# Kernel optimization log

Measured on AMD Instinct MI355X. Metric: run time of the kernel, lower is better.

Reference implementation:

```python
"""Hybrid interleaved decoder trunk: 4 layers cycling through three token mixers.

Layer i uses token mixer (i mod 3) alone: 0 = multi-head latent attention
(low-rank compressed q / kv, decoupled rotary key), 1 = short gated convolution
mixer, 2 = differential attention with ALiBi. Every layer is followed by a
conv-gated MLP. Every sub-layer is sandwich-normalised: RMSNorm before it and
RMSNorm on its output before the residual add. 16 learned meta tokens are
prepended before layer 0 and dropped at the end. All mixing is causal.

Inputs: x (BATCH, SEQ, D_MODEL) float32 plus the stacked per-layer parameters.
Output: (BATCH, SEQ, D_MODEL).
"""
import math
import jax, jax.numpy as jnp
from jax import lax

D_MODEL = 1024
BATCH = 8
SEQ = 4096
DEPTH = 4

N_MIXERS = 3
N_A = (DEPTH + 2) // 3
N_B = (DEPTH + 1) // 3
N_C = DEPTH // 3
N_META = 16
Q_BLOCK = 128
EPS = 1e-6

MLA_HEADS = 16
MLA_Q_RANK = 256
MLA_KV_RANK = 128
MLA_NOPE = 64
MLA_ROPE = 32
MLA_V = 64
ROPE_THETA = 10000.0

SC_WIDTH = 3

DIFF_HEADS = 8
DIFF_HEAD_DIM = D_MODEL // DIFF_HEADS // 2
LAMBDA_INIT_SCALE = 0.1

D_FF = 2816
FFN_CONV_WIDTH = 3


def rms_norm(x, g):
    xf = x.astype(jnp.float32)
    y = xf * lax.rsqrt(jnp.mean(xf * xf, axis=-1, keepdims=True) + EPS)
    return (y * g.astype(jnp.float32)).astype(x.dtype)


def causal_dwconv(h, w):
    """Depthwise causal conv over positions. h: (B, L, C), w: (K, C); w[K-1] taps position t."""
    K = w.shape[0]
    L = h.shape[1]
    hp = jnp.pad(h, ((0, 0), (K - 1, 0), (0, 0)))
    y = w[K - 1] * hp[:, K - 1:K - 1 + L]
    for j in range(K - 1):
        y = y + w[j] * hp[:, j:j + L]
    return y


def rope_tables(L, dtype):
    inv_freq = ROPE_THETA ** (-jnp.arange(0, MLA_ROPE, 2, dtype=jnp.float32) / MLA_ROPE)
    ang = jnp.arange(L, dtype=jnp.float32)[:, None] * inv_freq[None, :]
    return jnp.cos(ang).astype(dtype), jnp.sin(ang).astype(dtype)


def apply_rope(x, cos, sin):
    x1, x2 = jnp.split(x, 2, axis=-1)
    return jnp.concatenate([x1 * cos - x2 * sin, x2 * cos + x1 * sin], axis=-1)


def alibi_slopes(n_heads):
    return 2.0 ** (-8.0 * jnp.arange(1, n_heads + 1, dtype=jnp.float32) / n_heads)


def sweep_causal_queries(block_fn, q):
    """q: (B, L, ...), L = N_META + n * Q_BLOCK. The meta tokens form their own
    leading partial query block; the real positions are swept in Q_BLOCK blocks.
    block_fn(q_blk, q_pos) -> (B, Tq, ...)."""
    B, L = q.shape[0], q.shape[1]
    n_blk = (L - N_META) // Q_BLOCK
    pos = jnp.arange(L, dtype=jnp.int32)
    out_meta = block_fn(q[:, :N_META], pos[:N_META])
    q_rest = jnp.moveaxis(q[:, N_META:].reshape(B, n_blk, Q_BLOCK, *q.shape[2:]), 1, 0)
    pos_rest = pos[N_META:].reshape(n_blk, Q_BLOCK)
    out_rest = lax.map(lambda a: block_fn(a[0], a[1]), (q_rest, pos_rest))
    out_rest = jnp.moveaxis(out_rest, 0, 1).reshape(B, L - N_META, *out_rest.shape[3:])
    return jnp.concatenate([out_meta, out_rest], axis=1)


def mla_mixer(h, w_in, g_q, g_kv, w_uq, w_ukv, w_o, cos, sin):
    B, L, _ = h.shape
    c = h @ w_in
    c_q, c_kv, k_r = jnp.split(c, [MLA_Q_RANK, MLA_Q_RANK + MLA_KV_RANK], axis=-1)
    q = (rms_norm(c_q, g_q) @ w_uq).reshape(B, L, MLA_HEADS, MLA_NOPE + MLA_ROPE)
    kv = (rms_norm(c_kv, g_kv) @ w_ukv).reshape(B, L, MLA_HEADS, MLA_NOPE + MLA_V)
    q_nope, q_rope = jnp.split(q, [MLA_NOPE], axis=-1)
    k_nope, v = jnp.split(kv, [MLA_NOPE], axis=-1)
    q = jnp.concatenate([q_nope, apply_rope(q_rope, cos[:, None, :], sin[:, None, :])], axis=-1)
    k_rope = apply_rope(k_r, cos, sin)
    k = jnp.concatenate(
        [k_nope, jnp.broadcast_to(k_rope[:, :, None, :], (B, L, MLA_HEADS, MLA_ROPE))], axis=-1)
    scale = (MLA_NOPE + MLA_ROPE) ** -0.5
    k_pos = jnp.arange(L, dtype=jnp.int32)

    def block(qb, q_pos):
        s = jnp.einsum('bqhd,bkhd->bhqk', qb, k).astype(jnp.float32) * scale
        s = jnp.where(k_pos[None, :] <= q_pos[:, None], s, -jnp.inf)
        p = jax.nn.softmax(s, axis=-1).astype(v.dtype)
        return jnp.einsum('bhqk,bkhd->bqhd', p, v)

    o = sweep_causal_queries(block, q)
    return o.reshape(B, L, MLA_HEADS * MLA_V) @ w_o


def short_conv_mixer(h, w_in, w_conv, w_out):
    gate_b, gate_c, u = jnp.split(h @ w_in, 3, axis=-1)
    return (gate_b * causal_dwconv(gate_c * u, w_conv)) @ w_out


def diff_attn_mixer(h, w_in, lq1, lk1, lq2, lk2, g_sub, w_o, lambda_init):
    B, L, _ = h.shape
    H, d = DIFF_HEADS, DIFF_HEAD_DIM
    q, k, v = jnp.split(h @ w_in, 3, axis=-1)
    q = q.reshape(B, L, H, 2, d)
    k = k.reshape(B, L, H, 2, d)
    v = v.reshape(B, L, H, 2 * d)
    f32 = jnp.float32
    lam = (jnp.exp(jnp.sum(lq1.astype(f32) * lk1.astype(f32)))
           - jnp.exp(jnp.sum(lq2.astype(f32) * lk2.astype(f32))) + lambda_init)
    slopes = alibi_slopes(H)
    k_pos = jnp.arange(L, dtype=jnp.int32)
    scale = d ** -0.5

    def block(qb, q_pos):
        s = jnp.einsum('bqhmd,bkhmd->bhmqk', qb, k).astype(f32) * scale
        dist = (q_pos[:, None] - k_pos[None, :]).astype(f32)
        s = s - slopes[None, :, None, None, None] * dist
        s = jnp.where(k_pos[None, :] <= q_pos[:, None], s, -jnp.inf)
        p = jax.nn.softmax(s, axis=-1)
        a = (p[:, :, 0] - lam * p[:, :, 1]).astype(v.dtype)
        return jnp.einsum('bhqk,bkhe->bqhe', a, v)

    o = sweep_causal_queries(block, q)
    o = rms_norm(o, g_sub) * (1.0 - lambda_init)
    return o.reshape(B, L, H * 2 * d) @ w_o


def conv_glu_ffn(h, w_up, w_conv, w_down):
    g, u = jnp.split(causal_dwconv(h @ w_up, w_conv), 2, axis=-1)
    return (jax.nn.silu(g) * u) @ w_down


def setup_inputs(seed: int = 0) -> dict:
    key = jax.random.key(seed)
    ks = jax.random.split(key, 23)
    f32 = jnp.float32

    def nrm(k, shape, scale):
        return jax.random.normal(k, shape, f32) * scale

    def gain(k, shape):
        return 1.0 + 0.1 * jax.random.normal(k, shape, f32)

    D, F = D_MODEL, D_FF
    Hd = DIFF_HEADS * 2 * DIFF_HEAD_DIM
    return {
        "x": nrm(ks[0], (BATCH, SEQ, D), 1.0),
        "meta_tokens": nrm(ks[1], (N_META, D), 1.0),
        "norms": gain(ks[2], (DEPTH, 4, D)),
        "mla_w_in": nrm(ks[3], (N_A, D, MLA_Q_RANK + MLA_KV_RANK + MLA_ROPE), D ** -0.5),
        "mla_norm_q": gain(ks[4], (N_A, MLA_Q_RANK)),
        "mla_norm_kv": gain(ks[5], (N_A, MLA_KV_RANK)),
        "mla_w_uq": nrm(ks[6], (N_A, MLA_Q_RANK, MLA_HEADS * (MLA_NOPE + MLA_ROPE)), MLA_Q_RANK ** -0.5),
        "mla_w_ukv": nrm(ks[7], (N_A, MLA_KV_RANK, MLA_HEADS * (MLA_NOPE + MLA_V)), MLA_KV_RANK ** -0.5),
        "mla_w_o": nrm(ks[8], (N_A, MLA_HEADS * MLA_V, D), (MLA_HEADS * MLA_V) ** -0.5),
        "sc_w_in": nrm(ks[9], (N_B, D, 3 * D), D ** -0.5),
        "sc_conv": nrm(ks[10], (N_B, SC_WIDTH, D), SC_WIDTH ** -0.5),
        "sc_w_out": nrm(ks[11], (N_B, D, D), D ** -0.5),
        "diff_w_in": nrm(ks[12], (N_C, D, 3 * Hd), D ** -0.5),
        "diff_lambda_q1": nrm(ks[13], (N_C, DIFF_HEAD_DIM), LAMBDA_INIT_SCALE),
        "diff_lambda_k1": nrm(ks[14], (N_C, DIFF_HEAD_DIM), LAMBDA_INIT_SCALE),
        "diff_lambda_q2": nrm(ks[15], (N_C, DIFF_HEAD_DIM), LAMBDA_INIT_SCALE),
        "diff_lambda_k2": nrm(ks[16], (N_C, DIFF_HEAD_DIM), LAMBDA_INIT_SCALE),
        "diff_subln": gain(ks[17], (N_C, 2 * DIFF_HEAD_DIM)),
        "diff_w_o": nrm(ks[18], (N_C, Hd, D), Hd ** -0.5),
        "ffn_w_up": nrm(ks[19], (DEPTH, D, 2 * F), D ** -0.5),
        "ffn_conv": nrm(ks[20], (DEPTH, FFN_CONV_WIDTH, 2 * F), FFN_CONV_WIDTH ** -0.5),
        "ffn_w_down": nrm(ks[21], (DEPTH, F, D), F ** -0.5),
    }


def reference(x, meta_tokens, norms, mla_w_in, mla_norm_q, mla_norm_kv, mla_w_uq, mla_w_ukv,
              mla_w_o, sc_w_in, sc_conv, sc_w_out, diff_w_in, diff_lambda_q1, diff_lambda_k1,
              diff_lambda_q2, diff_lambda_k2, diff_subln, diff_w_o, ffn_w_up, ffn_conv, ffn_w_down):
    B = x.shape[0]
    meta = jnp.broadcast_to(meta_tokens[None].astype(x.dtype), (B, N_META, D_MODEL))
    h = jnp.concatenate([meta, x], axis=1)
    L = h.shape[1]
    cos, sin = rope_tables(L, x.dtype)
    for i in range(DEPTH):
        kind, j = i % N_MIXERS, i // N_MIXERS
        hn = rms_norm(h, norms[i, 0])
        if kind == 0:
            m = mla_mixer(hn, mla_w_in[j], mla_norm_q[j], mla_norm_kv[j], mla_w_uq[j],
                          mla_w_ukv[j], mla_w_o[j], cos, sin)
        elif kind == 1:
            m = short_conv_mixer(hn, sc_w_in[j], sc_conv[j], sc_w_out[j])
        else:
            lambda_init = 0.8 - 0.6 * math.exp(-0.3 * i)
            m = diff_attn_mixer(hn, diff_w_in[j], diff_lambda_q1[j], diff_lambda_k1[j],
                                diff_lambda_q2[j], diff_lambda_k2[j], diff_subln[j],
                                diff_w_o[j], lambda_init)
        h = h + rms_norm(m, norms[i, 1])
        f = conv_glu_ffn(rms_norm(h, norms[i, 2]), ffn_w_up[i], ffn_conv[i], ffn_w_down[i])
        h = h + rms_norm(f, norms[i, 3])
    return h[:, N_META:]
```

## Files before the change

### kernel.hip

```cpp
#include <hip/hip_runtime.h>
#include <hip/hip_cooperative_groups.h>
#include <cstdio>
#include <cstdint>
namespace cg = cooperative_groups;

#ifndef MK_MULTI
#define MK_MULTI 0
#endif

namespace pg8 {
#define PG8_LAS __attribute__((address_space(3)))
typedef unsigned short bf16_t;
typedef short bf16x8 __attribute__((ext_vector_type(8)));
typedef float f32x4 __attribute__((ext_vector_type(4)));
typedef unsigned u32x4 __attribute__((ext_vector_type(4)));
typedef unsigned u32x2 __attribute__((ext_vector_type(2)));
constexpr int BM = 256, BK = 64, HALF = 128, HTB = HALF * BK * 2  , STAGE_BYTES = 8 * HTB, NXCD = 8, WGM = 8;

__host__ __device__ __forceinline__ int lds_byte(int r, int c) { const int st = (r >> 4) * 2 + (c >> 5), rr = r & 15, cc = c & 31, ob = rr * 64 + cc * 2; return st * 1024 + (ob ^ (((ob >> 9) & 1) << 5)); }
__host__ __device__ __forceinline__ void stage_rc(int b, int& R, int& C) { const int st = b / 1024, sb = b % 1024, swz = sb ^ (((sb >> 9) & 1) << 5); R = (st >> 1) * 16 + swz / 64; C = (st & 1) * 32 + (swz % 64) / 2; }
__host__ __device__ __forceinline__ int perm32(int rho) { const int n = rho >> 4, i = rho & 15; return 8 * (i >> 2) + 4 * n + (i & 3); }

struct Unit { int pm, pn; };
struct Gemm { const bf16_t* A; const bf16_t* Bt; int K; };
// ... 211 lines not shown
                    if (ok) { u32x2 w; w.x = pk2(r[0], r[1]); w.y = pk2(r[2], r[3]); *(u32x2*)(ACT + (size_t)grow * 2816 + col) = w; }
                }
        }
    }
};
}

#define LAS __attribute__((address_space(3)))
typedef unsigned short bf16_t;
typedef short bf16x8 __attribute__((ext_vector_type(8)));
typedef short s16x4 __attribute__((ext_vector_type(4)));
typedef float f32x4 __attribute__((ext_vector_type(4)));
typedef float f32x16 __attribute__((ext_vector_type(16)));
typedef unsigned u32x4 __attribute__((ext_vector_type(4)));
typedef unsigned u32x2 __attribute__((ext_vector_type(2)));
using pg8::pk2;

constexpr int NW = 8, NT_BLK = NW * 64;
constexpr int DM = 1024, NB = 8, SEQ = 4096, NMETA = 16, SL = 4112, MROWS = NB * SL  , MP = 33024  , FF = 2816, DEPTH = 4;
constexpr float EPS = 1e-6f;
static_assert(SL == pg8::SEQ_L, "seq");
constexpr int NM = MP / 256;
constexpr int NM_UP = 133;

constexpr size_t MiB = 1u << 20;
constexpr size_t WS_ROPE = 1 * MiB;
constexpr size_t WS_HM = 2 * MiB;
constexpr size_t WS_W = 4 * MiB;
constexpr size_t WS_XN = 97 * MiB;
constexpr size_t ROWB = (size_t)MP * 2048;
constexpr size_t WS_MO = WS_XN + ROWB;
constexpr size_t WS_R = WS_MO + ROWB;
constexpr size_t WS_END = WS_R + 230 * MiB;
constexpr size_t W_MLA_IN = 0, SZ_MLA_IN = 512 * 1024;
constexpr size_t W_MLA_UQ = W_MLA_IN + 2 * SZ_MLA_IN, SZ_MLA_UQ = 1536 * 256;
constexpr size_t W_MLA_UKV = W_MLA_UQ + 2 * SZ_MLA_UQ, SZ_MLA_UKV = 2048 * 256;
constexpr size_t W_MLA_O = W_MLA_UKV + 2 * SZ_MLA_UKV, SZ_SQ = 1024 * 1024;
constexpr size_t W_SC_IN = W_MLA_O + 2 * SZ_SQ, SZ_3D = 3072 * 1024;
constexpr size_t W_SC_OUT = W_SC_IN + SZ_3D;
constexpr size_t W_DF_IN = W_SC_OUT + SZ_SQ;
constexpr size_t W_DF_O = W_DF_IN + SZ_3D;
constexpr size_t W_UP = W_DF_O + SZ_SQ, SZ_UP = 5632 * 1024;
constexpr size_t W_DN = W_UP + 4 * SZ_UP, SZ_DN = 1024 * 2816;
constexpr size_t W_TOTAL = W_DN + 4 * SZ_DN;
static_assert(WS_W + W_TOTAL * 2 + 8192 <= WS_XN, "weights fit");
constexpr size_t R_NQ = 0, R_NKV = 17 * MiB, R_Q = 34 * MiB, R_C = 34 * MiB, R_K = 131 * MiB;
static_assert(R_K + (size_t)MP * 1536 * 2 <= 230 * MiB && R_Q + (size_t)MP * 1536 * 2 <= R_K && (size_t)MP * 3072 * 2 <= 230 * MiB, "R map");

constexpr int LDS_BYTES = 131072 + 1024;

struct Args { const float* in[22]; float* out; unsigned char* ws; int ph_lo, ph_hi; };

#define GASP __attribute__((address_space(1)))
#define INP(i) ld_inp<(i)>()
template <int I> __device__ __forceinline__ const float* ld_inp() {
    unsigned long long v; asm volatile("s_load_dwordx2 %0, %1, %2\n\ts_waitcnt lgkmcnt(0)" : "=s"(v) : "s"(__builtin_amdgcn_kernarg_segment_ptr()), "i"(I * 8));
    return (const float*)(GASP const float*)v;
}
__device__ __forceinline__ float lane_xor(float v, int lane, int o) { return __builtin_bit_cast(float, __builtin_amdgcn_ds_bpermute((lane ^ o) << 2, __builtin_bit_cast(int, v))); }
__device__ __forceinline__ float wave_sum(float v, int lane) {
#pragma unroll
    for (int o = 1; o < 64; o <<= 1) v += lane_xor(v, lane, o);
    return v;
}
__device__ __forceinline__ float bf2f(unsigned short b) { return __builtin_bit_cast(float, (unsigned)b << 16); }
__device__ __forceinline__ float bflo(unsigned w) { return __builtin_bit_cast(float, w << 16); }
__device__ __forceinline__ float bfhi(unsigned w) { return __builtin_bit_cast(float, w & 0xffff0000u); }
__device__ __forceinline__ float* hrow(float* out, float* hm, int m) {
    const int b = m / SL, t = m - b * SL;
    return t < NMETA ? hm + (size_t)(b * NMETA + t) * DM : out + ((size_t)b * SEQ + (t - NMETA)) * DM;
}

__device__ __forceinline__ void cvt_weight(const float* W, int Ks, int Ns, bf16_t* WT, int Kd, int Nd, int mode, LAS float* scr, int gw, int NGW, int lane, int& base) {
    const int nblk = Nd / 32, nitems = (Kd / 64) * nblk;
    int first = (gw - base) % NGW; if (first < 0) first += NGW;
    base = (base + nitems) % NGW;
    for (int it = first; it < nitems; it += NGW) {
        const int kb = it / nblk, nb = it - kb * nblk, k0 = 64 * kb, p0 = 32 * nb;
        int lc = p0;
        if (mode == 1) { const int pn = p0 >> 8, j = p0 & 255; lc = (j < 128) ? 128 * pn + j : FF + 128 * pn + (j - 128); }
        const bool zero = (lc >= Ns) || (k0 >= Ks);
        { f32x4 v[8];
#pragma unroll
          for (int i = 0; i < 8; ++i) { const int kk = 8 * i + (lane >> 3); v[i] = zero ? (f32x4){0.f, 0.f, 0.f, 0.f} : *(const f32x4*)(W + (size_t)(k0 + kk) * Ns + lc + 4 * (lane & 7)); }
#pragma unroll
          for (int i = 0; i < 8; ++i) { const int kk = 8 * i + (lane >> 3); LAS float* d = scr + kk * 33 + 4 * (lane & 7); d[0] = v[i].x; d[1] = v[i].y; d[2] = v[i].z; d[3] = v[i].w; } }
        asm volatile("s_waitcnt lgkmcnt(0)" ::: "memory");
        const int c = lane & 7;
#pragma unroll
        for (int j = 0; j < 4; ++j) { const int n = (lane >> 3) + 8 * j; const LAS float* s = scr + (8 * c) * 33 + n;
            u32x4 o; o.x = pk2(s[0 * 33], s[1 * 33]); o.y = pk2(s[2 * 33], s[3 * 33]); o.z = pk2(s[4 * 33], s[5 * 33]); o.w = pk2(s[6 * 33], s[7 * 33]);
            *(u32x4*)(WT + (size_t)(p0 + n) * Kd + k0 + 8 * c) = o; }
        asm volatile("s_waitcnt lgkmcnt(0)" ::: "memory");
    }
}

__device__ __forceinline__ void rms_store_bf16(const f32x4 (&v)[4], const float* g, bf16_t* orow, int lane) {
    float s = 0.f;
#pragma unroll
    for (int j = 0; j < 4; ++j) s += (v[j].x * v[j].x + v[j].y * v[j].y) + (v[j].z * v[j].z + v[j].w * v[j].w);
    const float r = rsqrtf(wave_sum(s, lane) * (1.f / DM) + EPS);
#pragma unroll
    for (int j = 0; j < 4; ++j) { const f32x4 gg = *(const f32x4*)(g + 4 * lane + 256 * j);
        u32x2 w; w.x = pk2(v[j].x * r * gg.x, v[j].y * r * gg.y); w.y = pk2(v[j].z * r * gg.z, v[j].w * r * gg.w);
        *(u32x2*)(orow + 4 * lane + 256 * j) = w; }
}

__device__ __forceinline__ s16x4 vtr(const LAS unsigned char* p) { typedef short v4i16_t __attribute__((ext_vector_type(4)));
    return __builtin_bit_cast(s16x4, __builtin_amdgcn_ds_read_tr16_b64_v4i16((LAS v4i16_t*)p)); }
__device__ __forceinline__ int crow(int r, int hi) { return (r & 3) + 8 * (r >> 2) + 4 * hi; }
__device__ __forceinline__ float xhalf_max(float m) { auto rr = __builtin_amdgcn_permlane32_swap(__float_as_uint(m), __float_as_uint(m), false, false); return fmaxf(__uint_as_float(rr[0]), __uint_as_float(rr[1])); }
__device__ __forceinline__ float xhalf_sum(float m) { auto rr = __builtin_amdgcn_permlane32_swap(__float_as_uint(m), __float_as_uint(m), false, false); return __uint_as_float(rr[0]) + __uint_as_float(rr[1]); }

template <int DQK, int DV, bool ALIBI, bool DUAL = false, bool FAST = false>
__device__ __forceinline__ void attn_unit(LAS unsigned char* lds, const bf16_t* Qh, int qpitch, const bf16_t* Kh, int kpitch, const bf16_t* Vh, int vpitch, bf16_t* Oh, int opitch,
                                          int q_lo, int q_hi, float c1, float c2, int tid_in, float lam = 0.f, const float* gsub = nullptr, float oscale = 1.f) {
    constexpr int KW = DUAL ? 2 * DQK : DQK;
    constexpr int KP = KW * 2 + 16, VP = DV * 2 + 64, KBYTES = 64 * KP, VBYTES = 64 * VP, BUF = KBYTES + VBYTES;
    constexpr int KCH = KW / 8, VCH = DV / 8, NKC = 64 * KCH, NVC = 64 * VCH, KPT = (NKC + NT_BLK - 1) / NT_BLK, VPT = (NVC + NT_BLK - 1) / NT_BLK;
    static_assert(2 * KBYTES + 3 * VBYTES <= 131072, "attention LDS");
    int tid_ = tid_in; asm volatile("" : "+v"(tid_));
    const int tid = tid_, lane = tid & 63, r32 = lane & 31, hi = lane >> 5; const int wid = __builtin_amdgcn_readfirstlane(tid >> 6);
    const int mapi = DUAL ? (wid >> 2) : 0;
    const int wq0 = q_lo + 32 * (DUAL ? (wid & 3) : wid), qpos = wq0 + r32;
    const int NT = (q_hi + 63) >> 6;
    const int wlast = (wq0 < q_hi) ? ((((wq0 + 31) < (q_hi - 1)) ? (wq0 + 31) : (q_hi - 1)) >> 6) : -1;
    bf16x8 qf[DQK / 16];
    { const int qrow = qpos < SL ? qpos : SL - 1;
#pragma unroll
      for (int st = 0; st < DQK / 16; ++st) { qf[st] = *(const bf16x8*)(Qh + (size_t)qrow * qpitch + mapi * DQK + 16 * st + 8 * hi);
          if (FAST && ALIBI) {
              u32x4 w = __builtin_bit_cast(u32x4, qf[st]);
#pragma unroll
              for (int e = 0; e < 4; ++e) w[e] = pk2(bflo(w[e]) * c1, bfhi(w[e]) * c1);
              qf[st] = __builtin_bit_cast(bf16x8, w); } } }
    f32x16 o[DV / 32];
#pragma unroll
    for (int d = 0; d < DV / 32; ++d) o[d] = f32x16{};
    float mrun = FAST ? 0.f : -INFINITY, lrun = 0.f;
    f32x16 negm = f32x16{}, osum = f32x16{};
    const bf16x8 ones8 = (bf16x8){0x3F80, 0x3F80, 0x3F80, 0x3F80, 0x3F80, 0x3F80, 0x3F80, 0x3F80};
    u32x4 kreg[2][KPT], vreg[2][VPT];
#define AT_LOAD(t, S) do { \
    _Pragma("unroll") for (int i_ = 0; i_ < KPT; ++i_) { const int c_ = tid + NT_BLK * i_; if (c_ < NKC) { const int key_ = c_ / KCH, ch_ = c_ - key_ * KCH; kreg[S][i_] = *(const u32x4*)(Kh + (size_t)((t) * 64 + key_) * kpitch + ch_ * 8); } } \
    _Pragma("unroll") for (int i_ = 0; i_ < VPT; ++i_) { const int c_ = tid + NT_BLK * i_; if (c_ < NVC) { const int key_ = c_ / VCH, ch_ = c_ - key_ * VCH; vreg[S][i_] = *(const u32x4*)(Vh + (size_t)((t) * 64 + key_) * vpitch + ch_ * 8); } } } while (0)
#define AT_STORE(kb, vs, S) do { \
    _Pragma("unroll") for (int i_ = 0; i_ < KPT; ++i_) { const int c_ = tid + NT_BLK * i_; if (c_ < NKC) { const int key_ = c_ / KCH, ch_ = c_ - key_ * KCH; *(LAS u32x4*)(lds + (kb) * KBYTES + key_ * KP + ch_ * 16) = kreg[S][i_]; } } \
    _Pragma("unroll") for (int i_ = 0; i_ < VPT; ++i_) { const int c_ = tid + NT_BLK * i_; if (c_ < NVC) { const int key_ = c_ / VCH, ch_ = c_ - key_ * VCH; *(LAS u32x4*)(lds + 2 * KBYTES + (vs) * VBYTES + key_ * VP + ch_ * 16) = vreg[S][i_]; } } } while (0)
    const bool late = wid >= 4;
    AT_LOAD(0, 0); AT_STORE(0, 0, 0);
    if (1 < NT) AT_LOAD(1, 1);
    __syncthreads();
    const int vb = (4 * hi + ((lane & 15) >> 2)) * VP + (16 * ((lane >> 4) & 1) + 4 * (lane & 3)) * 2;
    bf16x8 pb[4];
#define AT_PV(vslot) do { const LAS unsigned char* vb_ = lds + 2 * KBYTES + (vslot) * VBYTES + vb; \
    _Pragma("unroll") for (int d = 0; d < DV / 32; ++d) _Pragma("unroll") for (int ks = 0; ks < 4; ++ks) { \
        const s16x4 lo_ = vtr(vb_ + (16 * ks) * VP + 64 * d), up_ = vtr(vb_ + (16 * ks + 8) * VP + 64 * d); \
        const bf16x8 a_ = (bf16x8){lo_[0], lo_[1], lo_[2], lo_[3], up_[0], up_[1], up_[2], up_[3]}; \
        o[d] = __builtin_amdgcn_mfma_f32_32x32x16_bf16(a_, pb[ks], o[d], 0, 0, 0); } \
    if (FAST) { _Pragma("unroll") for (int ks = 0; ks < 4; ++ks) osum = __builtin_amdgcn_mfma_f32_32x32x16_bf16(ones8, pb[ks], osum, 0, 0, 0); } } while (0)
    int vprev = 0, vcur = 0, vnext = 1;
    for (int t2 = 0; t2 < NT; t2 += 2) {
#pragma unroll
    for (int par = 0; par < 2; ++par) {
        const int t = t2 + par; if (t >= NT) break;
        const int buf = par;
        if (t + 2 < NT) AT_LOAD(t + 2, par);
        if (late && t >= 1 && t - 1 <= wlast) AT_PV(vprev);
        if (t <= wlast) {
            const LAS unsigned char* kb_ = lds + buf * KBYTES + r32 * KP + 16 * hi + mapi * (DQK * 2);
            f32x16 s0 = FAST ? negm : f32x16{}, s1 = FAST ? negm : f32x16{};
#pragma unroll
            for (int st = 0; st < DQK / 16; ++st) {
                const bf16x8 a0 = *(const LAS bf16x8*)(kb_ + 32 * st), a1 = *(const LAS bf16x8*)(kb_ + 32 * KP + 32 * st);
                s0 = __builtin_amdgcn_mfma_f32_32x32x16_bf16(a0, qf[st], s0, 0, 0, 0);
                s1 = __builtin_amdgcn_mfma_f32_32x32x16_bf16(a1, qf[st], s1, 0, 0, 0);
            }
            const int kbase = t * 64 + 4 * hi - qpos;
            if (ALIBI) {
                const float b0 = c2 * (float)kbase;
#pragma unroll
                for (int r = 0; r < 16; ++r) { const float kr = (float)((r & 3) + 8 * (r >> 2));
                    if (FAST) { s0[r] += fmaf(c2, kr, b0); s1[r] += fmaf(c2, kr + 32.f, b0); }
                    else { s0[r] = fmaf(s0[r], c1, fmaf(c2, kr, b0)); s1[r] = fmaf(s1[r], c1, fmaf(c2, kr + 32.f, b0)); } }
            }
            if (t * 64 + 63 > wq0) {
#pragma unroll
                for (int r = 0; r < 16; ++r) { const int dk = kbase + (r & 3) + 8 * (r >> 2); if (dk > 0) s0[r] = -INFINITY; if (dk + 32 > 0) s1[r] = -INFINITY; }
            }
            float mx = fmaxf(s0[0], s1[0]);
#pragma unroll
            for (int r = 1; r < 16; ++r) mx = fmaxf(fmaxf(mx, s0[r]), s1[r]);
            mx = xhalf_max(mx);
            if (FAST) {
                if (t == 0 || __any(mx > 8.f)) {
                    const float dl = (t == 0) ? mx : fmaxf(mx, 0.f);
                    mrun += dl;
#pragma unroll
                    for (int r = 0; r < 16; ++r) { s0[r] -= dl; s1[r] -= dl; negm[r] = -mrun; }
                    if (t != 0) { const float f = __builtin_amdgcn_exp2f(-dl);
#pragma unroll
                        for (int r = 0; r < 16; ++r) osum[r] *= f;
#pragma unroll
                        for (int d = 0; d < DV / 32; ++d)
#pragma unroll
                            for (int r = 0; r < 16; ++r) o[d][r] *= f; }
                }
#pragma unroll
                for (int r = 0; r < 16; ++r) { s0[r] = __builtin_amdgcn_exp2f(s0[r]); s1[r] = __builtin_amdgcn_exp2f(s1[r]); }
            } else {
            if (!ALIBI) mx *= c1;
            const float mn = fmaxf(mrun, mx);
            if (__any(mn != mrun)) {
                const float alpha = __builtin_amdgcn_exp2f(mrun - mn);
                lrun *= alpha;
#pragma unroll
                for (int d = 0; d < DV / 32; ++d)
#pragma unroll
                    for (int r = 0; r < 16; ++r) o[d][r] *= alpha;
                mrun = mn;
            }
            float ps = 0.f;
#pragma unroll
            for (int r = 0; r < 16; ++r) {
                if (ALIBI) { s0[r] = __builtin_amdgcn_exp2f(s0[r] - mn); s1[r] = __builtin_amdgcn_exp2f(s1[r] - mn); }
                else { s0[r] = __builtin_amdgcn_exp2f(fmaf(s0[r], c1, -mn)); s1[r] = __builtin_amdgcn_exp2f(fmaf(s1[r], c1, -mn)); }
                ps += s0[r] + s1[r]; }
            lrun += ps;
            }
            { u32x4 w;
              w.x = pk2(s0[0], s0[1]); w.y = pk2(s0[2], s0[3]); w.z = pk2(s0[4], s0[5]); w.w = pk2(s0[6], s0[7]); pb[0] = __builtin_bit_cast(bf16x8, w);
              w.x = pk2(s0[8], s0[9]); w.y = pk2(s0[10], s0[11]); w.z = pk2(s0[12], s0[13]); w.w = pk2(s0[14], s0[15]); pb[1] = __builtin_bit_cast(bf16x8, w);
              w.x = pk2(s1[0], s1[1]); w.y = pk2(s1[2], s1[3]); w.z = pk2(s1[4], s1[5]); w.w = pk2(s1[6], s1[7]); pb[2] = __builtin_bit_cast(bf16x8, w);
              w.x = pk2(s1[8], s1[9]); w.y = pk2(s1[10], s1[11]); w.z = pk2(s1[12], s1[13]); w.w = pk2(s1[14], s1[15]); pb[3] = __builtin_bit_cast(bf16x8, w); }
            if (!late) AT_PV(vcur);
        }
        if (t + 1 < NT) AT_STORE(buf ^ 1, vnext, par ^ 1);
        __syncthreads();
        vprev = vcur; vcur = vnext; vnext = (vnext == 2) ? 0 : vnext + 1;
    }
    }
    if (late && NT - 1 <= wlast) AT_PV(vprev);
    __syncthreads();
#undef AT_PV
#undef AT_LOAD
#undef AT_STORE
    const float ltot = FAST ? osum[0] : xhalf_sum(lrun), inv = 1.f / ltot;
    if (!DUAL) {
        if (qpos < q_hi) {
            bf16_t* op = Oh + (size_t)qpos * opitch + 4 * hi;
#pragma unroll
            for (int d = 0; d < DV / 32; ++d)
#pragma unroll
                for (int g4 = 0; g4 < 4; ++g4) { u32x2 w; w.x = pk2(o[d][4 * g4] * inv, o[d][4 * g4 + 1] * inv); w.y = pk2(o[d][4 * g4 + 2] * inv, o[d][4 * g4 + 3] * inv);
                    *(u32x2*)(op + 32 * d + 8 * g4) = w; }
        }
    } else {
        LAS f32x4* xo = (LAS f32x4*)lds + (wid & 3) * (DV / 8) * 64 + lane;
        if (wid >= 4) {
#pragma unroll
            for (int d = 0; d < DV / 32; ++d)
#pragma unroll
                for (int g4 = 0; g4 < 4; ++g4) xo[(4 * d + g4) * 64] = (f32x4){o[d][4 * g4] * inv, o[d][4 * g4 + 1] * inv, o[d][4 * g4 + 2] * inv, o[d][4 * g4 + 3] * inv};
        }
        __syncthreads();
        if (wid < 4) {
            float ss = 0.f;
#pragma unroll
            for (int d = 0; d < DV / 32; ++d)
#pragma unroll
                for (int g4 = 0; g4 < 4; ++g4) { const f32x4 o1 = xo[(4 * d + g4) * 64];
#pragma unroll
                    for (int j = 0; j < 4; ++j) { const float v = o[d][4 * g4 + j] * inv - lam * o1[j]; o[d][4 * g4 + j] = v; ss += v * v; } }
            ss = xhalf_sum(ss);
            const float rr = rsqrtf(ss * (1.f / DV) + EPS) * oscale;
            if (qpos < q_hi) {
                bf16_t* op = Oh + (size_t)qpos * opitch + 4 * hi;
#pragma unroll
                for (int d = 0; d < DV / 32; ++d)
#pragma unroll
                    for (int g4 = 0; g4 < 4; ++g4) { const f32x4 gg = *(const f32x4*)(gsub + 32 * d + 8 * g4 + 4 * hi);
                        u32x2 w; w.x = pk2(o[d][4 * g4] * rr * gg.x, o[d][4 * g4 + 1] * rr * gg.y); w.y = pk2(o[d][4 * g4 + 2] * rr * gg.z, o[d][4 * g4 + 3] * rr * gg.w);
                        *(u32x2*)(op + 32 * d + 8 * g4) = w; }
            }
        }
        __syncthreads();
    }
}

template <int MODE, int ABL = 0>
__device__ __forceinline__ void attn_phase(LAS unsigned char* lds, const bf16_t* Qb, const bf16_t* Kb, const bf16_t* Vb, bf16_t* Ob, int vcu, int G, int tid) {
    constexpr float L2E = 1.4426950408889634f;
    for (int flat = vcu; flat < 1024 + 128; flat += G) {
        int bh, ua, ub;
        if (flat < 1024) { const int f = flat & 255; bh = f >> 1; const int p = (f & 1) * 4 + (flat >> 8); ua = 16 - p; ub = 1 + p; }
        else { bh = flat - 1024; ua = 0; ub = -1; }
        const int b = bh >> 4, h = bh & 15;
        const size_t row0 = (size_t)b * SL;
#pragma unroll 1
        for (int k = 0; k < 2; ++k) {
            const int u = k ? ub : ua; if (u < 0) break;
            const int q_lo = u ? 16 + 256 * (u - 1) : 0, q_hi = u ? q_lo + 256 : 16;
            attn_unit<96, 64, false, false, true>(lds, Qb + row0 * 1536 + h * 96, 1536, Kb + row0 * 1536 + h * 96, 1536, Vb + row0 * 1024 + h * 64, 1024, Ob + row0 * 1024 + h * 64, 1024,
                                     q_lo, q_hi, 0.10206207261596577f * L2E, 0.f, tid);
        }
    }
}
__device__ __forceinline__ void diff_attn_phase(LAS unsigned char* lds, const bf16_t* QKV, bf16_t* Y, const float* lq1, const float* lk1, const float* lq2, const float* lk2, const float* gsub,
                                                float lambda_init, int vcu, int G, int tid) {
    constexpr float L2E = 1.4426950408889634f;
    const int lane = tid & 63;
    const float lam = __expf(wave_sum(lq1[lane] * lk1[lane], lane)) - __expf(wave_sum(lq2[lane] * lk2[lane], lane)) + lambda_init;
    for (int flat = vcu; flat < 1024 + 64; flat += G) {
        int bh, ua, ub;
        if (flat < 1024) { const int f = flat & 255; bh = f >> 2; const int p = (f & 3) * 4 + (flat >> 8); ua = 32 - p; ub = 1 + p; }
        else { bh = flat - 1024; ua = 0; ub = -1; }
        const int b = bh >> 3, h = bh & 7;
        const size_t row0 = (size_t)b * SL;
#pragma unroll 1
        for (int k = 0; k < 2; ++k) {
            const int u = k ? ub : ua; if (u < 0) break;
            const int q_lo = u ? 16 + 128 * (u - 1) : 0, q_hi = u ? q_lo + 128 : 16;
            attn_unit<64, 128, true, true, true>(lds, QKV + row0 * 3072 + h * 128, 3072, QKV + row0 * 3072 + 1024 + h * 128, 3072, QKV + row0 * 3072 + 2048 + h * 128, 3072, Y + row0 * 1024 + h * 128, 1024,
                                           q_lo, q_hi, 0.125f * L2E, exp2f(-(float)(h + 1)) * L2E, tid, lam, gsub, 1.f - lambda_init);
        }
    }
}

__device__ __forceinline__ void init_rows(const float* x, const float* meta, float* out, float* hm, const float* g0, bf16_t* XN, int gw, int NGW, int lane) {
    constexpr int RB = 4;
    for (int m0 = gw; m0 < MROWS; m0 += NGW * RB) {
        f32x4 v[RB][4];
#pragma unroll
        for (int k = 0; k < RB; ++k) { const int m = m0 + k * NGW, mc = m < MROWS ? m : MROWS - 1; const int b = mc / SL, t = mc - b * SL;
            const float* src = t < NMETA ? meta + (size_t)t * DM : x + ((size_t)b * SEQ + (t - NMETA)) * DM;
#pragma unroll
            for (int j = 0; j < 4; ++j) v[k][j] = __builtin_nontemporal_load((const f32x4*)(src + 4 * lane + 256 * j)); }
#pragma unroll
        for (int k = 0; k < RB; ++k) { const int m = m0 + k * NGW; if (m < MROWS) { float* h = hrow(out, hm, m);
#pragma unroll
            for (int j = 0; j < 4; ++j) __builtin_nontemporal_store(v[k][j], (f32x4*)(h + 4 * lane + 256 * j));
            rms_store_bf16(v[k], g0, XN + (size_t)m * DM, lane); } }
    }
}
__device__ __forceinline__ void nr_rows(const bf16_t* MO, float* out, float* hm, const float* ga, const float* gb, bf16_t* XN, int gw, int NGW, int lane) {
    constexpr int RB = 4;
    for (int m0 = gw; m0 < MROWS; m0 += NGW * RB) {
        float* h[RB]; u32x2 w[RB][4]; f32x4 hv[RB][4];
#pragma unroll
        for (int k = 0; k < RB; ++k) { const int m = m0 + k * NGW; const int mc = m < MROWS ? m : MROWS - 1; h[k] = hrow(out, hm, mc);
#pragma unroll
            for (int j = 0; j < 4; ++j) { w[k][j] = __builtin_nontemporal_load((const u32x2*)(MO + (size_t)mc * DM + 4 * lane + 256 * j)); hv[k][j] = __builtin_nontemporal_load((const f32x4*)(h[k] + 4 * lane + 256 * j)); } }
        float s[RB];
#pragma unroll
        for (int k = 0; k < RB; ++k) { s[k] = 0.f;
#pragma unroll
            for (int j = 0; j < 4; ++j) { const float a0 = bflo(w[k][j].x), a1 = bfhi(w[k][j].x), a2 = bflo(w[k][j].y), a3 = bfhi(w[k][j].y); s[k] += (a0 * a0 + a1 * a1) + (a2 * a2 + a3 * a3); } }
#pragma unroll
        for (int o = 1; o < 64; o <<= 1) {
#pragma unroll
            for (int k = 0; k < RB; ++k) s[k] += lane_xor(s[k], lane, o); }
        float s2[RB];
#pragma unroll
        for (int k = 0; k < RB; ++k) { const float r = rsqrtf(s[k] * (1.f / DM) + EPS); s2[k] = 0.f;
#pragma unroll
            for (int j = 0; j < 4; ++j) { const f32x4 gg = *(const f32x4*)(ga + 4 * lane + 256 * j);
                const f32x4 y = (f32x4){bflo(w[k][j].x), bfhi(w[k][j].x), bflo(w[k][j].y), bfhi(w[k][j].y)};
                hv[k][j] = hv[k][j] + y * r * gg;
                s2[k] += (hv[k][j].x * hv[k][j].x + hv[k][j].y * hv[k][j].y) + (hv[k][j].z * hv[k][j].z + hv[k][j].w * hv[k][j].w); } }
#pragma unroll
        for (int k = 0; k < RB; ++k) { if (m0 + k * NGW < MROWS) {
#pragma unroll
            for (int j = 0; j < 4; ++j) __builtin_nontemporal_store(hv[k][j], (f32x4*)(h[k] + 4 * lane + 256 * j)); } }
        if (gb) {
#pragma unroll
            for (int o = 1; o < 64; o <<= 1) {
#pragma unroll
                for (int k = 0; k < RB; ++k) s2[k] += lane_xor(s2[k], lane, o); }
#pragma unroll
            for (int k = 0; k < RB; ++k) { const int m = m0 + k * NGW; if (m < MROWS) { const float r2 = rsqrtf(s2[k] * (1.f / DM) + EPS);
#pragma unroll
                for (int j = 0; j < 4; ++j) { const f32x4 gg = *(const f32x4*)(gb + 4 * lane + 256 * j);
                    u32x2 ov; ov.x = pk2(hv[k][j].x * r2 * gg.x, hv[k][j].y * r2 * gg.y); ov.y = pk2(hv[k][j].z * r2 * gg.z, hv[k][j].w * r2 * gg.w);
                    *(u32x2*)(XN + (size_t)m * DM + 4 * lane + 256 * j) = ov; } } }
        }
    }
}
__device__ __forceinline__ void mla_norm_rows(const bf16_t* C, const float* gq, const float* gkv, const float* rope, bf16_t* NQ, bf16_t* NKV, bf16_t* Kb, int gw, int NGW, int lane) {
    for (int m = gw; m < MROWS; m += NGW) {
        const bf16_t* c = C + (size_t)m * 512;
        const int t = m % SL;
        { const u32x2 w = *(const u32x2*)(c + 4 * lane); const float a0 = bflo(w.x), a1 = bfhi(w.x), a2 = bflo(w.y), a3 = bfhi(w.y);
          const unsigned w2 = *(const unsigned*)(c + 256 + 2 * lane); const float b0 = bflo(w2), b1 = bfhi(w2);
          float sq = a0 * a0 + a1 * a1 + a2 * a2 + a3 * a3, skv = b0 * b0 + b1 * b1;
#pragma unroll
          for (int o = 1; o < 64; o <<= 1) { const float t1 = lane_xor(sq, lane, o), t2 = lane_xor(skv, lane, o); sq += t1; skv += t2; }
          const float r = rsqrtf(sq * (1.f / 256.f) + EPS), r2 = rsqrtf(skv * (1.f / 128.f) + EPS);
          const f32x4 gg = *(const f32x4*)(gq + 4 * lane);
          u32x2 o; o.x = pk2(a0 * r * gg.x, a1 * r * gg.y); o.y = pk2(a2 * r * gg.z, a3 * r * gg.w); *(u32x2*)(NQ + (size_t)m * 256 + 4 * lane) = o;
          *(unsigned*)(NKV + (size_t)m * 256 + 2 * lane) = pk2(b0 * r2 * gkv[2 * lane], b1 * r2 * gkv[2 * lane + 1]);
          *(unsigned*)(NKV + (size_t)m * 256 + 128 + 2 * lane) = 0u; }
        { const int e = lane & 31, i = e & 15;
          const float xs = bf2f(c[384 + e]), xo = bf2f(c[384 + (e ^ 16)]);
          const float cs = rope[t * 32 + i], sn = rope[t * 32 + 16 + i];
          const float v = (e < 16) ? (xs * cs - xo * sn) : (xs * cs + xo * sn);
          const unsigned short vb = (unsigned short)pg8::f2bf(v);
          bf16_t* kr = Kb + (size_t)m * 1536 + 64 + e;
#pragma unroll
          for (int k = 0; k < 8; ++k) kr[((lane >> 5) + 2 * k) * 96] = vb; }
    }
}
__device__ __forceinline__ void sc_rows(const bf16_t* T, const float* cw, bf16_t* Y, int gw, int NGW, int lane) {
    for (int m = gw; m < MROWS; m += NGW) {
        const int t = m % SL;
#pragma unroll
        for (int half = 0; half < 2; ++half) {
            const int col = 8 * lane + 512 * half;
            const bf16_t* p = T + (size_t)m * 3072 + col;
            const u32x4 gb = *(const u32x4*)p;
            u32x4 gc[3], uu[3];
#pragma unroll
            for (int k = 0; k < 3; ++k) { const bool ok = t >= k; const bf16_t* q = p - (ok ? (size_t)k * 3072 : 0);
                gc[k] = *(const u32x4*)(q + 1024); uu[k] = *(const u32x4*)(q + 2048); if (!ok) { gc[k] = (u32x4){0u, 0u, 0u, 0u}; } }
            float w[3][8];
#pragma unroll
            for (int k = 0; k < 3; ++k) { const f32x4 a = *(const f32x4*)(cw + k * DM + col), b2 = *(const f32x4*)(cw + k * DM + col + 4);
                w[k][0] = a.x; w[k][1] = a.y; w[k][2] = a.z; w[k][3] = a.w; w[k][4] = b2.x; w[k][5] = b2.y; w[k][6] = b2.z; w[k][7] = b2.w; }
            unsigned ow[4];
#pragma unroll
            for (int e2 = 0; e2 < 4; ++e2) {
                float r2[2];
#pragma unroll
                for (int q = 0; q < 2; ++q) { const int e = 2 * e2 + q; float acc = 0.f;
#pragma unroll
                    for (int k = 0; k < 3; ++k) { const float g = q ? bfhi(gc[k][e2]) : bflo(gc[k][e2]), u = q ? bfhi(uu[k][e2]) : bflo(uu[k][e2]); acc += w[2 - k][e] * (g * u); }
                    r2[q] = (q ? bfhi(gb[e2]) : bflo(gb[e2])) * acc; }
                ow[e2] = pk2(r2[0], r2[1]);
            }
            *(u32x4*)(Y + (size_t)m * DM + col) = (u32x4){ow[0], ow[1], ow[2], ow[3]};
        }
    }
}
__device__ __forceinline__ void diff_combine_rows(const bf16_t* O01, const float* lq1, const float* lk1, const float* lq2, const float* lk2, const float* gsub, float lambda_init, bf16_t* Y,
                                                  int gw, int NGW, int lane) {
    const float lam = __expf(wave_sum(lq1[lane] * lk1[lane], lane)) - __expf(wave_sum(lq2[lane] * lk2[lane], lane)) + lambda_init;
    const int head = lane >> 3, sub = lane & 7;
    float g[16];
#pragma unroll
    for (int i = 0; i < 16; ++i) g[i] = gsub[16 * sub + i] * (1.f - lambda_init);
    for (int m = gw; m < MROWS; m += NGW) {
        const bf16_t* p0 = O01 + (size_t)m * 2048 + (2 * head) * 128 + 16 * sub;
        const u32x4 a0 = __builtin_nontemporal_load((const u32x4*)p0), a1 = __builtin_nontemporal_load((const u32x4*)(p0 + 8)), b0 = __builtin_nontemporal_load((const u32x4*)(p0 + 128)), b1 = __builtin_nontemporal_load((const u32x4*)(p0 + 136));
        float d[16]; float s = 0.f;
#pragma unroll
        for (int i = 0; i < 4; ++i) {
            d[2 * i] = bflo(a0[i]) - lam * bflo(b0[i]); d[2 * i + 1] = bfhi(a0[i]) - lam * bfhi(b0[i]);
            d[8 + 2 * i] = bflo(a1[i]) - lam * bflo(b1[i]); d[8 + 2 * i + 1] = bfhi(a1[i]) - lam * bfhi(b1[i]); }
#pragma unroll
        for (int i = 0; i < 16; ++i) s += d[i] * d[i];
        s += lane_xor(s, lane, 1); s += lane_xor(s, lane, 2); s += lane_xor(s, lane, 4);
        const float r = rsqrtf(s * (1.f / 128.f) + EPS);
        u32x4 o0, o1;
#pragma unroll
        for (int i = 0; i < 4; ++i) { o0[i] = pk2(d[2 * i] * r * g[2 * i], d[2 * i + 1] * r * g[2 * i + 1]); o1[i] = pk2(d[8 + 2 * i] * r * g[8 + 2 * i], d[9 + 2 * i] * r * g[9 + 2 * i]); }
        bf16_t* q = Y + (size_t)m * DM + head * 128 + 16 * sub;
        *(u32x4*)q = o0; *(u32x4*)(q + 8) = o1;
    }
}

__device__ __forceinline__ void p0_prologue(LAS unsigned char* lds, bf16_t* Wb, float* rope, float* out, float* hm, bf16_t* XN, int gw, int NGW, int lane, int wave, int bx, int tid, int G) {
    const float* norms = INP(2);
    LAS float* scr = (LAS float*)(lds + wave * 16384);
    int cbase = 0;
        for (int j = 0; j < 2; ++j) {
            cvt_weight(INP(3) + (size_t)j * 1024 * 416, 1024, 416, Wb + W_MLA_IN + j * SZ_MLA_IN, 1024, 512, 0, scr, gw, NGW, lane, cbase);
            cvt_weight(INP(6) + (size_t)j * 256 * 1536, 256, 1536, Wb + W_MLA_UQ + j * SZ_MLA_UQ, 256, 1536, 0, scr, gw, NGW, lane, cbase);
            cvt_weight(INP(7) + (size_t)j * 128 * 2048, 128, 2048, Wb + W_MLA_UKV + j * SZ_MLA_UKV, 256, 2048, 0, scr, gw, NGW, lane, cbase);
            cvt_weight(INP(8) + (size_t)j * 1024 * 1024, 1024, 1024, Wb + W_MLA_O + j * SZ_SQ, 1024, 1024, 0, scr, gw, NGW, lane, cbase);
        }
        cvt_weight(INP(9), 1024, 3072, Wb + W_SC_IN, 1024, 3072, 0, scr, gw, NGW, lane, cbase);
        cvt_weight(INP(11), 1024, 1024, Wb + W_SC_OUT, 1024, 1024, 0, scr, gw, NGW, lane, cbase);
        cvt_weight(INP(12), 1024, 3072, Wb + W_DF_IN, 1024, 3072, 0, scr, gw, NGW, lane, cbase);
        cvt_weight(INP(18), 1024, 1024, Wb + W_DF_O, 1024, 1024, 0, scr, gw, NGW, lane, cbase);
        for (int i = 0; i < DEPTH; ++i) {
            cvt_weight(INP(19) + (size_t)i * 1024 * 5632, 1024, 5632, Wb + W_UP + i * SZ_UP, 1024, 5632, 1, scr, gw, NGW, lane, cbase);
            cvt_weight(INP(21) + (size_t)i * 2816 * 1024, 2816, 1024, Wb + W_DN + i * SZ_DN, 2816, 1024, 0, scr, gw, NGW, lane, cbase);
        }
        for (int idx = bx * NT_BLK + tid; idx < SL * 16; idx += G * NT_BLK) {
            const int pos = idx >> 4, i = idx & 15;
            const float invf = exp2f(-(float)(2 * i) * (13.287712379549449f / 32.f));
            const float ang = (float)pos * invf;
            double rev = (double)ang * 0.15915494309189535; rev -= floor(rev);
// ... 212 lines not shown
```

Measured before the change: 6.641 ms.

## Simplify attention K/V prefetch to single-register stage, batch MLA norm rows, nontemporal weight loads

The attention loop drops its two-deep register prefetch, which held two sets of K/V registers, and instead loads tile t+1 into a single register set while computing tile t. This lowers register pressure but gives less latency hiding. The MLA norm/rope routine now processes four rows per wave at a time, issuing all loads up front and interleaving the cross-lane reductions to raise memory-level parallelism. Weight conversion reads now use nontemporal loads to avoid polluting the cache.

Result: no change. 6.620 ms (-0.3%).

```diff
diff --git a/kernel.hip b/kernel.hip
--- a/kernel.hip
+++ b/kernel.hip
@@ -317,7 +317,7 @@
         const bool zero = (lc >= Ns) || (k0 >= Ks);
         { f32x4 v[8];
 #pragma unroll
-          for (int i = 0; i < 8; ++i) { const int kk = 8 * i + (lane >> 3); v[i] = zero ? (f32x4){0.f, 0.f, 0.f, 0.f} : *(const f32x4*)(W + (size_t)(k0 + kk) * Ns + lc + 4 * (lane & 7)); }
+          for (int i = 0; i < 8; ++i) { const int kk = 8 * i + (lane >> 3); v[i] = zero ? (f32x4){0.f, 0.f, 0.f, 0.f} : __builtin_nontemporal_load((const f32x4*)(W + (size_t)(k0 + kk) * Ns + lc + 4 * (lane & 7))); }
 #pragma unroll
           for (int i = 0; i < 8; ++i) { const int kk = 8 * i + (lane >> 3); LAS float* d = scr + kk * 33 + 4 * (lane & 7); d[0] = v[i].x; d[1] = v[i].y; d[2] = v[i].z; d[3] = v[i].w; } }
         asm volatile("s_waitcnt lgkmcnt(0)" ::: "memory");
@@ -375,16 +375,15 @@
     float mrun = FAST ? 0.f : -INFINITY, lrun = 0.f;
     f32x16 negm = f32x16{}, osum = f32x16{};
     const bf16x8 ones8 = (bf16x8){0x3F80, 0x3F80, 0x3F80, 0x3F80, 0x3F80, 0x3F80, 0x3F80, 0x3F80};
-    u32x4 kreg[2][KPT], vreg[2][VPT];
-#define AT_LOAD(t, S) do { \
-    _Pragma("unroll") for (int i_ = 0; i_ < KPT; ++i_) { const int c_ = tid + NT_BLK * i_; if (c_ < NKC) { const int key_ = c_ / KCH, ch_ = c_ - key_ * KCH; kreg[S][i_] = *(const u32x4*)(Kh + (size_t)((t) * 64 + key_) * kpitch + ch_ * 8); } } \
-    _Pragma("unroll") for (int i_ = 0; i_ < VPT; ++i_) { const int c_ = tid + NT_BLK * i_; if (c_ < NVC) { const int key_ = c_ / VCH, ch_ = c_ - key_ * VCH; vreg[S][i_] = *(const u32x4*)(Vh + (size_t)((t) * 64 + key_) * vpitch + ch_ * 8); } } } while (0)
-#define AT_STORE(kb, vs, S) do { \
-    _Pragma("unroll") for (int i_ = 0; i_ < KPT; ++i_) { const int c_ = tid + NT_BLK * i_; if (c_ < NKC) { const int key_ = c_ / KCH, ch_ = c_ - key_ * KCH; *(LAS u32x4*)(lds + (kb) * KBYTES + key_ * KP + ch_ * 16) = kreg[S][i_]; } } \
-    _Pragma("unroll") for (int i_ = 0; i_ < VPT; ++i_) { const int c_ = tid + NT_BLK * i_; if (c_ < NVC) { const int key_ = c_ / VCH, ch_ = c_ - key_ * VCH; *(LAS u32x4*)(lds + 2 * KBYTES + (vs) * VBYTES + key_ * VP + ch_ * 16) = vreg[S][i_]; } } } while (0)
+    u32x4 kreg[KPT], vreg[VPT];
+#define AT_LOAD(t) do { \
+    _Pragma("unroll") for (int i_ = 0; i_ < KPT; ++i_) { const int c_ = tid + NT_BLK * i_; if (c_ < NKC) { const int key_ = c_ / KCH, ch_ = c_ - key_ * KCH; kreg[i_] = *(const u32x4*)(Kh + (size_t)((t) * 64 + key_) * kpitch + ch_ * 8); } } \
+    _Pragma("unroll") for (int i_ = 0; i_ < VPT; ++i_) { const int c_ = tid + NT_BLK * i_; if (c_ < NVC) { const int key_ = c_ / VCH, ch_ = c_ - key_ * VCH; vreg[i_] = *(const u32x4*)(Vh + (size_t)((t) * 64 + key_) * vpitch + ch_ * 8); } } } while (0)
+#define AT_STORE(kb, vs) do { \
+    _Pragma("unroll") for (int i_ = 0; i_ < KPT; ++i_) { const int c_ = tid + NT_BLK * i_; if (c_ < NKC) { const int key_ = c_ / KCH, ch_ = c_ - key_ * KCH; *(LAS u32x4*)(lds + (kb) * KBYTES + key_ * KP + ch_ * 16) = kreg[i_]; } } \
+    _Pragma("unroll") for (int i_ = 0; i_ < VPT; ++i_) { const int c_ = tid + NT_BLK * i_; if (c_ < NVC) { const int key_ = c_ / VCH, ch_ = c_ - key_ * VCH; *(LAS u32x4*)(lds + 2 * KBYTES + (vs) * VBYTES + key_ * VP + ch_ * 16) = vreg[i_]; } } } while (0)
     const bool late = wid >= 4;
-    AT_LOAD(0, 0); AT_STORE(0, 0, 0);
-    if (1 < NT) AT_LOAD(1, 1);
+    AT_LOAD(0); AT_STORE(0, 0);
     __syncthreads();
     const int vb = (4 * hi + ((lane & 15) >> 2)) * VP + (16 * ((lane >> 4) & 1) + 4 * (lane & 3)) * 2;
     bf16x8 pb[4];
@@ -395,12 +394,9 @@
         o[d] = __builtin_amdgcn_mfma_f32_32x32x16_bf16(a_, pb[ks], o[d], 0, 0, 0); } \
     if (FAST) { _Pragma("unroll") for (int ks = 0; ks < 4; ++ks) osum = __builtin_amdgcn_mfma_f32_32x32x16_bf16(ones8, pb[ks], osum, 0, 0, 0); } } while (0)
     int vprev = 0, vcur = 0, vnext = 1;
-    for (int t2 = 0; t2 < NT; t2 += 2) {
-#pragma unroll
-    for (int par = 0; par < 2; ++par) {
-        const int t = t2 + par; if (t >= NT) break;
-        const int buf = par;
-        if (t + 2 < NT) AT_LOAD(t + 2, par);
+    for (int t = 0; t < NT; ++t) {
+        const int buf = t & 1;
+        if (t + 1 < NT) AT_LOAD(t + 1);
         if (late && t >= 1 && t - 1 <= wlast) AT_PV(vprev);
         if (t <= wlast) {
             const LAS unsigned char* kb_ = lds + buf * KBYTES + r32 * KP + 16 * hi + mapi * (DQK * 2);
@@ -470,10 +466,9 @@
               w.x = pk2(s1[8], s1[9]); w.y = pk2(s1[10], s1[11]); w.z = pk2(s1[12], s1[13]); w.w = pk2(s1[14], s1[15]); pb[3] = __builtin_bit_cast(bf16x8, w); }
             if (!late) AT_PV(vcur);
         }
-        if (t + 1 < NT) AT_STORE(buf ^ 1, vnext, par ^ 1);
+        if (t + 1 < NT) AT_STORE(buf ^ 1, vnext);
         __syncthreads();
         vprev = vcur; vcur = vnext; vnext = (vnext == 2) ? 0 : vnext + 1;
-    }
     }
     if (late && NT - 1 <= wlast) AT_PV(vprev);
     __syncthreads();
@@ -622,27 +617,36 @@
     }
 }
 __device__ __forceinline__ void mla_norm_rows(const bf16_t* C, const float* gq, const float* gkv, const float* rope, bf16_t* NQ, bf16_t* NKV, bf16_t* Kb, int gw, int NGW, int lane) {
-    for (int m = gw; m < MROWS; m += NGW) {
-        const bf16_t* c = C + (size_t)m * 512;
-        const int t = m % SL;
-        { const u32x2 w = *(const u32x2*)(c + 4 * lane); const float a0 = bflo(w.x), a1 = bfhi(w.x), a2 = bflo(w.y), a3 = bfhi(w.y);
-          const unsigned w2 = *(const unsigned*)(c + 256 + 2 * lane); const float b0 = bflo(w2), b1 = bfhi(w2);
-          float sq = a0 * a0 + a1 * a1 + a2 * a2 + a3 * a3, skv = b0 * b0 + b1 * b1;
-#pragma unroll
-          for (int o = 1; o < 64; o <<= 1) { const float t1 = lane_xor(sq, lane, o), t2 = lane_xor(skv, lane, o); sq += t1; skv += t2; }
-          const float r = rsqrtf(sq * (1.f / 256.f) + EPS), r2 = rsqrtf(skv * (1.f / 128.f) + EPS);
-          const f32x4 gg = *(const f32x4*)(gq + 4 * lane);
-          u32x2 o; o.x = pk2(a0 * r * gg.x, a1 * r * gg.y); o.y = pk2(a2 * r * gg.z, a3 * r * gg.w); *(u32x2*)(NQ + (size_t)m * 256 + 4 * lane) = o;
-          *(unsigned*)(NKV + (size_t)m * 256 + 2 * lane) = pk2(b0 * r2 * gkv[2 * lane], b1 * r2 * gkv[2 * lane + 1]);
-          *(unsigned*)(NKV + (size_t)m * 256 + 128 + 2 * lane) = 0u; }
-        { const int e = lane & 31, i = e & 15;
-          const float xs = bf2f(c[384 + e]), xo = bf2f(c[384 + (e ^ 16)]);
-          const float cs = rope[t * 32 + i], sn = rope[t * 32 + 16 + i];
-          const float v = (e < 16) ? (xs * cs - xo * sn) : (xs * cs + xo * sn);
-          const unsigned short vb = (unsigned short)pg8::f2bf(v);
-          bf16_t* kr = Kb + (size_t)m * 1536 + 64 + e;
-#pragma unroll
-          for (int k = 0; k < 8; ++k) kr[((lane >> 5) + 2 * k) * 96] = vb; }
+    constexpr int RB = 4;
+    const f32x4 gg = *(const f32x4*)(gq + 4 * lane); const float gk0 = gkv[2 * lane], gk1 = gkv[2 * lane + 1];
+    const int e = lane & 31, i = e & 15;
+    for (int m0 = gw; m0 < MROWS; m0 += NGW * RB) {
+        u32x2 wq[RB]; unsigned wk[RB]; unsigned short xs_[RB], xo_[RB]; float cs[RB], sn[RB];
+#pragma unroll
+        for (int k = 0; k < RB; ++k) { const int m = m0 + k * NGW, mc = m < MROWS ? m : MROWS - 1; const bf16_t* c = C + (size_t)mc * 512; const int t = mc % SL;
+            wq[k] = *(const u32x2*)(c + 4 * lane); wk[k] = *(const unsigned*)(c + 256 + 2 * lane); xs_[k] = c[384 + e]; xo_[k] = c[384 + (e ^ 16)];
+            cs[k] = rope[t * 32 + i]; sn[k] = rope[t * 32 + 16 + i]; }
+        float sq[RB], skv[RB];
+#pragma unroll
+        for (int k = 0; k < RB; ++k) { const float a0 = bflo(wq[k].x), a1 = bfhi(wq[k].x), a2 = bflo(wq[k].y), a3 = bfhi(wq[k].y), b0 = bflo(wk[k]), b1 = bfhi(wk[k]);
+            sq[k] = a0 * a0 + a1 * a1 + a2 * a2 + a3 * a3; skv[k] = b0 * b0 + b1 * b1; }
+#pragma unroll
+        for (int o = 1; o < 64; o <<= 1) {
+#pragma unroll
+            for (int k = 0; k < RB; ++k) { const float t1 = lane_xor(sq[k], lane, o), t2 = lane_xor(skv[k], lane, o); sq[k] += t1; skv[k] += t2; } }
+#pragma unroll
+        for (int k = 0; k < RB; ++k) { const int m = m0 + k * NGW; if (m < MROWS) {
+            const float a0 = bflo(wq[k].x), a1 = bfhi(wq[k].x), a2 = bflo(wq[k].y), a3 = bfhi(wq[k].y), b0 = bflo(wk[k]), b1 = bfhi(wk[k]);
+            const float r = rsqrtf(sq[k] * (1.f / 256.f) + EPS), r2 = rsqrtf(skv[k] * (1.f / 128.f) + EPS);
+            u32x2 o; o.x = pk2(a0 * r * gg.x, a1 * r * gg.y); o.y = pk2(a2 * r * gg.z, a3 * r * gg.w); *(u32x2*)(NQ + (size_t)m * 256 + 4 * lane) = o;
+            *(unsigned*)(NKV + (size_t)m * 256 + 2 * lane) = pk2(b0 * r2 * gk0, b1 * r2 * gk1);
+            *(unsigned*)(NKV + (size_t)m * 256 + 128 + 2 * lane) = 0u;
+            const float xs = bf2f(xs_[k]), xo = bf2f(xo_[k]);
+            const float v = (e < 16) ? (xs * cs[k] - xo * sn[k]) : (xs * cs[k] + xo * sn[k]);
+            const unsigned short vb = (unsigned short)pg8::f2bf(v);
+            bf16_t* kr = Kb + (size_t)m * 1536 + 64 + e;
+#pragma unroll
+            for (int q = 0; q < 8; ++q) kr[((lane >> 5) + 2 * q) * 96] = vb; } }
     }
 }
 __device__ __forceinline__ void sc_rows(const bf16_t* T, const float* cw, bf16_t* Y, int gw, int NGW, int lane) {
```
